# Optimization experiments

Measured on AMD Instinct MI355X. Metric: run time of the kernel, lower is better.

## Reference

```python
import jax
import jax.numpy as jnp
from jax import lax
import numpy as np

D_MODEL = 1024
BATCH = 1
SEQ = 16384
DEPTH = 4

GRID_W = 64
CTX_LEN = 256
HEAD_DIM = 64
BRANCH_WIDTH = 256
N_BRANCH = 4
A_HEADS = 4
A_KV_HEADS = 2
A_GROUP = A_HEADS // A_KV_HEADS
Q_BLOCK = 128
ROPE_THETA = 10000.0
B_HEADS = 4
B_KEY_DIM = 64
B_VAL_DIM = 64
B_CHUNK = 64
C_GROUPS = 4
C_GROUP_DIM = BRANCH_WIDTH // C_GROUPS
C_WINDOWS = (2, 4, 8, 16)
D_HEADS = 4
NA_WIN_R = 8
NA_WIN_C = 16
D_FF = 2816
N_MOD = 9
EPS = 1e-6
ATTN_SCALE = HEAD_DIM ** -0.5

IN_SPLITS = (
    A_HEADS * HEAD_DIM, A_KV_HEADS * HEAD_DIM, A_KV_HEADS * HEAD_DIM,
    B_HEADS * B_KEY_DIM, B_HEADS * B_KEY_DIM, B_HEADS * B_KEY_DIM, B_HEADS * B_VAL_DIM, B_HEADS * B_VAL_DIM,
    BRANCH_WIDTH,
    D_HEADS * HEAD_DIM, D_HEADS * HEAD_DIM, D_HEADS * HEAD_DIM,
    N_BRANCH * D_MODEL,
)
IN_WIDTH = sum(IN_SPLITS)


def rmsnorm(x, g):
    xf = x.astype(jnp.float32)
    y = xf * lax.rsqrt(jnp.mean(xf * xf, axis=-1, keepdims=True) + EPS)
    return (y * g.astype(jnp.float32)).astype(x.dtype)


def modulate(x, shift, scale):
    return x * (1 + scale) + shift


def swiglu(z, wg, wu, wd):
    return (jax.nn.silu(z @ wg) * (z @ wu)) @ wd


def ffn_half(z, shift, scale, gate, norm, wg, wu, wd):
    return z + 0.5 * gate * swiglu(modulate(rmsnorm(z, norm), shift, scale), wg, wu, wd)


def rope_tables(n):
    t = jnp.arange(n, dtype=jnp.int32)
    half = HEAD_DIM // 2
    inv = 1.0 / (ROPE_THETA ** (jnp.arange(0, half, 2, dtype=jnp.float32) / half))
    ang_r = (t // GRID_W).astype(jnp.float32)[:, None] * inv
    ang_c = (t % GRID_W).astype(jnp.float32)[:, None] * inv
    tab = jnp.stack([jnp.cos(ang_r), jnp.sin(ang_r), jnp.cos(ang_c), jnp.sin(ang_c)])
    return tab[:, :, None, :]


def _rotate(x, cos, sin):
    x1, x2 = jnp.split(x, 2, axis=-1)
    return jnp.concatenate([x1 * cos - x2 * sin, x2 * cos + x1 * sin], axis=-1)


def apply_axial_rope(x, rope):
    half = HEAD_DIM // 2
    xf = x.astype(jnp.float32)
    out = jnp.concatenate([_rotate(xf[..., :half], rope[0], rope[1]),
                           _rotate(xf[..., half:], rope[2], rope[3])], axis=-1)
    return out.astype(x.dtype)


def dense_attend(q, k, v):
    s = jnp.einsum('bqhgd,bkhd->bhgqk', q, k).astype(jnp.float32) * ATTN_SCALE
    p = jax.nn.softmax(s, axis=-1).astype(v.dtype)
    return jnp.einsum('bhgqk,bkhd->bqhgd', p, v)


def gqa_mixer(q, k, v, qc, kc, vc, q_gain, k_gain, rope, with_ctx_out):
    b, t = q.shape[:2]

    def norm_heads(a, n, g):
        return rmsnorm(a.reshape(a.shape[0], a.shape[1], n, HEAD_DIM), g)

    ql = apply_axial_rope(norm_heads(q, A_HEADS, q_gain), rope)
    kl = apply_axial_rope(norm_heads(k, A_KV_HEADS, k_gain), rope)
    vl = v.reshape(b, t, A_KV_HEADS, HEAD_DIM)
    kcx = norm_heads(kc, A_KV_HEADS, k_gain)
    vcx = vc.reshape(b, vc.shape[1], A_KV_HEADS, HEAD_DIM)
    k_all = jnp.concatenate([kcx, kl], axis=1)
    v_all = jnp.concatenate([vcx, vl], axis=1)
    qb = ql.reshape(b, t // Q_BLOCK, Q_BLOCK, A_KV_HEADS, A_GROUP, HEAD_DIM)
    ob = lax.map(lambda blk: dense_attend(blk, k_all, v_all), jnp.moveaxis(qb, 1, 0))
    y = jnp.moveaxis(ob, 0, 1).reshape(b, t, BRANCH_WIDTH)
    if not with_ctx_out:
        return y, None
    qcx = norm_heads(qc, A_HEADS, q_gain).reshape(b, qc.shape[1], A_KV_HEADS, A_GROUP, HEAD_DIM)
    yc = dense_attend(qcx, kcx, vcx).reshape(b, qc.shape[1], BRANCH_WIDTH)
    return y, yc


def gla_chunk_scan(q, k, v, log_f, s0):
    b, t, h, _ = q.shape
    n = t // B_CHUNK

    def to_chunks(a):
        return a.reshape(b, n, B_CHUNK, h, a.shape[-1]).transpose(1, 0, 3, 2, 4)

    causal = jnp.tril(jnp.ones((B_CHUNK, B_CHUNK), dtype=bool))[:, :, None]

    def step(s, inp):
        qc, kc, vc, lc = inp
        cum = jnp.cumsum(lc, axis=2)
        diff = cum[:, :, :, None, :] - cum[:, :, None, :, :]
        decay = jnp.exp(jnp.where(causal, diff, -jnp.inf))
        att = jnp.einsum('bhtd,bhsd,bhtsd->bhts', qc, kc, decay)
        o = jnp.einsum('bhts,bhsv->bhtv', att, vc) + jnp.einsum('bhtd,bhdv->bhtv', qc * jnp.exp(cum), s)
        last = cum[:, :, -1:, :]
        s_new = jnp.exp(last[:, :, 0, :])[..., None] * s + jnp.einsum('bhsd,bhsv->bhdv', kc * jnp.exp(last - cum), vc)
        return s_new, o

    s_fin, o = lax.scan(step, s0, (to_chunks(q), to_chunks(k), to_chunks(v), to_chunks(log_f)))
    return o.transpose(1, 0, 3, 2, 4).reshape(b, t, h, v.shape[-1]), s_fin


def hgrn2_mixer(lat, cxt, lb, o_gain, with_ctx_out):
    def heads(a):
        return a.reshape(a.shape[0], a.shape[1], B_HEADS, -1).astype(jnp.float32)

    def gates(f_pre, lbd):
        f = lbd + (1.0 - lbd) * jax.nn.sigmoid(heads(f_pre))
        return 1.0 - f, jnp.log(f)

    ql, ffl, fbl, il, gl = lat
    qc, ffc, fbc, ic, gc = cxt
    qscale = B_KEY_DIM ** -0.5
    qlh, ilh = heads(ql) * qscale, heads(il)
    qch, ich = heads(qc) * qscale, heads(ic)
    s0 = jnp.zeros((ql.shape[0], B_HEADS, B_KEY_DIM, B_VAL_DIM), jnp.float32)
    o_lat, o_ctx = None, None
    for f_l, f_c, lbd, reverse in ((ffl, ffc, lb[0], False), (fbl, fbc, lb[1], True)):
        rev = (lambda a: jnp.flip(a, axis=1)) if reverse else (lambda a: a)
        kl, lfl = gates(f_l, lbd)
        kc, lfc = gates(f_c, lbd)
        oc, s_ctx = gla_chunk_scan(rev(qch), rev(kc), rev(ich), rev(lfc), s0)
        ol, _ = gla_chunk_scan(rev(qlh), rev(kl), rev(ilh), rev(lfl), s_ctx)
        o_lat = rev(ol) if o_lat is None else o_lat + rev(ol)
        o_ctx = rev(oc) if o_ctx is None else o_ctx + rev(oc)

    def readout(o, g):
        y = rmsnorm(o, o_gain) * jax.nn.silu(heads(g))
        return y.reshape(g.shape[0], g.shape[1], BRANCH_WIDTH).astype(g.dtype)

    y = readout(o_lat, gl)
    if not with_ctx_out:
        return y, None
    return y, readout(o_ctx, gc)


def window_mean(x, w):
    t = x.shape[1]
    xf = x.astype(jnp.float32)
    cs = jnp.concatenate([jnp.zeros_like(xf[:, :1]), lax.cumsum(xf, axis=1)], axis=1)
    pos = jnp.arange(t)
    lo = jnp.clip(pos - w // 2, 0, t)
    hi = jnp.clip(pos - w // 2 + w, 0, t)
    mean = (cs[:, hi] - cs[:, lo]) / (hi - lo).astype(jnp.float32)[None, :, None]
    return mean.astype(x.dtype)


def pool_mixer(xp, w_group, scale):
    b, t, _ = xp.shape
    xg = xp.reshape(b, t, C_GROUPS, C_GROUP_DIM)
    pooled = jnp.stack([window_mean(xg[:, :, g], w) - xg[:, :, g] for g, w in enumerate(C_WINDOWS)], axis=2)
    y = jnp.einsum('btgc,gcd->btgd', pooled, w_group).reshape(b, t, BRANCH_WIDTH)
    return y * scale


def na_mixer(q, k, v, qc, kc, vc, rel_bias, with_ctx_out):
    b, t = q.shape[:2]
    rows = t // GRID_W
    wr = min(NA_WIN_R, rows)
    wc = NA_WIN_C

    def grid(a):
        return a.reshape(b, rows, GRID_W, D_HEADS, HEAD_DIM)

    qg, kg, vg = grid(q), grid(k), grid(v)
    n_ctx = kc.shape[1]
    kcx = kc.reshape(b, n_ctx, D_HEADS, HEAD_DIM)
    vcx = vc.reshape(b, n_ctx, D_HEADS, HEAD_DIM)
    col = jnp.arange(GRID_W)
    col_idx = jnp.clip(col - wc // 2, 0, GRID_W - wc)[:, None] + jnp.arange(wc)
    dc_idx = col_idx - col[:, None] + (NA_WIN_C - 1)

    def row_block(r):
        rs = jnp.clip(r - wr // 2, 0, rows - wr)
        k_win = lax.dynamic_slice_in_dim(kg, rs, wr, axis=1)[:, :, col_idx]
        v_win = lax.dynamic_slice_in_dim(vg, rs, wr, axis=1)[:, :, col_idx]
        q_row = lax.dynamic_index_in_dim(qg, r, axis=1, keepdims=False)
        dr_idx = rs + jnp.arange(wr) - r + (NA_WIN_R - 1)
        bias = rel_bias[:, dr_idx][:, :, dc_idx]
        bias = jnp.transpose(bias, (0, 2, 1, 3)).reshape(D_HEADS, GRID_W, wr * wc).astype(jnp.float32)
        s_loc = jnp.einsum('bqhd,bwqjhd->bhqwj', q_row, k_win).reshape(b, D_HEADS, GRID_W, wr * wc)
        s_loc = s_loc.astype(jnp.float32) * ATTN_SCALE + bias
        s_ctx = jnp.einsum('bqhd,bkhd->bhqk', q_row, kcx).astype(jnp.float32) * ATTN_SCALE
        p = jax.nn.softmax(jnp.concatenate([s_ctx, s_loc], axis=-1), axis=-1).astype(v.dtype)
        p_ctx = p[..., :n_ctx]
        p_loc = p[..., n_ctx:].reshape(b, D_HEADS, GRID_W, wr, wc)
        return jnp.einsum('bhqk,bkhd->bqhd', p_ctx, vcx) + jnp.einsum('bhqwj,bwqjhd->bqhd', p_loc, v_win)

    o = lax.map(row_block, jnp.arange(rows))
    y = jnp.moveaxis(o, 0, 1).reshape(b, t, BRANCH_WIDTH)
    if not with_ctx_out:
        return y, None
    qcx = qc.reshape(b, n_ctx, D_HEADS, 1, HEAD_DIM)
    yc = dense_attend(qcx, kcx, vcx).reshape(b, n_ctx, BRANCH_WIDTH)
    return y, yc


def merge_branches(branches, gate_pre, w_branch, w_out):
    gates = jax.nn.sigmoid(gate_pre).reshape(gate_pre.shape[0], gate_pre.shape[1], N_BRANCH, D_MODEL)
    merged = gates[..., 0, :] * (branches[0] @ w_branch[0])
    for n in range(1, N_BRANCH):
        merged = merged + gates[..., n, :] * (branches[n] @ w_branch[n])
    return merged @ w_out


def token_mixing(xn, cn, w_in, a_q_norm, a_k_norm, lb, b_o_norm, c_w_group, c_scale, d_rel_bias,
                 w_branch, w_out, rope, with_ctx_out):
    offs = np.cumsum(IN_SPLITS)[:-1].tolist()
    pl = jnp.split(xn @ w_in, offs, axis=-1)
    pc = jnp.split(cn @ w_in, offs, axis=-1)
    ya, ya_c = gqa_mixer(pl[0], pl[1], pl[2], pc[0], pc[1], pc[2], a_q_norm, a_k_norm, rope, with_ctx_out)
    yb, yb_c = hgrn2_mixer(pl[3:8], pc[3:8], lb, b_o_norm, with_ctx_out)
    yp = pool_mixer(pl[8], c_w_group, c_scale)
    yd, yd_c = na_mixer(pl[9], pl[10], pl[11], pc[9], pc[10], pc[11], d_rel_bias, with_ctx_out)
    y_lat = merge_branches((ya, yb, yp, yd), pl[12], w_branch, w_out)
    if not with_ctx_out:
        return y_lat, None
    yp_c = pool_mixer(pc[8], c_w_group, c_scale)
    y_ctx = merge_branches((ya_c, yb_c, yp_c, yd_c), pc[12], w_branch, w_out)
    return y_lat, y_ctx


def setup_inputs(seed: int = 0) -> dict:
    key = jax.random.key(seed)
    ks = jax.random.split(key, 26)
    L, D = DEPTH, D_MODEL
# ... rest of the reference not shown
```

## Files before the change

kernel.hip:

```cpp
#include <hip/hip_runtime.h>
#include <hip/hip_cooperative_groups.h>
#include <cstdio>
#include <cstdint>
namespace cg = cooperative_groups;

#ifndef MK_PER_PHASE
#define MK_PER_PHASE 0
#endif

#ifndef PROBE_DBL
#define PROBE_DBL 0
#endif
#ifndef PHM
#define PHM 0xffff
#endif
#define LAS __attribute__((address_space(3)))
typedef unsigned short bf16_t;
typedef short bf16x8 __attribute__((ext_vector_type(8)));
typedef short s16x4 __attribute__((ext_vector_type(4)));
typedef float f32x4 __attribute__((ext_vector_type(4)));
typedef float f32x16 __attribute__((ext_vector_type(16)));
typedef unsigned u32x4 __attribute__((ext_vector_type(4)));
typedef unsigned u32x2 __attribute__((ext_vector_type(2)));

// ... 79 lines not shown


struct EpiSwiglu {
    static constexpr bool PERM = false;
    bf16_t* H;
    __device__ __forceinline__ void operator()(const f32x4 (&acc)[2][2][4][2], const Unit& u, int wr, int wc, int fr, int fq) const {
        const int row0 = u.pm * BM + wr * 64 + fr;
#pragma unroll
        for (int ai = 0; ai < 2; ++ai)
#pragma unroll
            for (int m = 0; m < 4; ++m) {
                bf16_t* rowp = H + (size_t)(row0 + ai * HALF + m * 16) * DFF;
#pragma unroll
                for (int bj = 0; bj < 2; ++bj) {
                    const int hid = (u.pn * 8 + bj * 4 + wc) * 16 + 4 * fq;
                    const f32x4 g = acc[ai][bj][m][0], up = acc[ai][bj][m][1];
                    u32x2 w; w.x = pk2(siluf_(g[0]) * up[0], siluf_(g[1]) * up[1]); w.y = pk2(siluf_(g[2]) * up[2], siluf_(g[3]) * up[3]);
                    *(u32x2*)(rowp + hid) = w;
                }
            }
    }
};
struct EpiResid {
    static constexpr bool PERM = false;
    float* X; const float* modl; int sel; float coef; int nkt_full; float* part; int ksh;
    __device__ __forceinline__ void operator()(const f32x4 (&acc)[2][2][4][2], const Unit& u, int wr, int wc, int fr, int fq) const {
        const float* mv = modl + (u.pm == (SEQ / BM) ? NMODV : 0) + sel * 1024;
        const int col0 = u.pn * BM + wc * 32 + 4 * fq;
        const bool split = u.nkt != nkt_full;
        float* base = split ? part + ((ptrdiff_t)(u.kt0 >> ksh) * 256 - (ptrdiff_t)u.pm * BM) * D : X;
#pragma unroll
        for (int bj = 0; bj < 2; ++bj)
#pragma unroll
            for (int n = 0; n < 2; ++n) {
                const f32x4 gv = *(const f32x4*)(mv + col0 + bj * HALF + n * 16) * coef;
#pragma unroll
                for (int ai = 0; ai < 2; ++ai)
#pragma unroll
                    for (int m = 0; m < 4; ++m) {
                        float* p = base + (size_t)(u.pm * BM + ai * HALF + wr * 64 + m * 16 + fr) * D + col0 + bj * HALF + n * 16;
                        const f32x4 dv = gv * acc[ai][bj][m][n];
                        if (split) *(f32x4*)p = dv;
                        else { const f32x4 xo = *(const f32x4*)p; *(f32x4*)p = xo + dv; }
                    }
            }
    }
};
struct EpiPlain {
    static constexpr bool PERM = true;
    bf16_t* O; int ldc;
    __device__ __forceinline__ void operator()(const f32x4 (&acc)[2][2][4][2], const Unit& u, int wr, int wc, int fr, int fq) const {
        const int row0 = u.pm * BM + wr * 64 + fr, col0 = u.pn * BM + wc * 32 + 8 * fq;
#pragma unroll
        for (int ai = 0; ai < 2; ++ai)
#pragma unroll
            for (int m = 0; m < 4; ++m) {
                bf16_t* rowp = O + (size_t)(row0 + ai * HALF + m * 16) * ldc + col0;
#pragma unroll
                for (int bj = 0; bj < 2; ++bj) {
                    const f32x4 v0 = acc[ai][bj][m][0], v1 = acc[ai][bj][m][1];
                    u32x4 w; w.x = pk2(v0[0], v0[1]); w.y = pk2(v0[2], v0[3]); w.z = pk2(v1[0], v1[1]); w.w = pk2(v1[2], v1[3]);
                    *(u32x4*)(rowp + bj * HALF) = w;
                }
            }
    }
};
struct EpiGate {
    static constexpr bool PERM = true;
    bf16_t* O; int ldc;
    __device__ __forceinline__ void operator()(const f32x4 (&acc)[2][2][4][2], const Unit& u, int wr, int wc, int fr, int fq) const {
        const int row0 = u.pm * BM + wr * 64 + fr, col0 = u.pn * BM + wc * 32 + 8 * fq;
#pragma unroll
        for (int ai = 0; ai < 2; ++ai)
#pragma unroll
            for (int m = 0; m < 4; ++m) {
                bf16_t* rowp = O + (size_t)(row0 + ai * HALF + m * 16) * ldc + col0;
#pragma unroll
                for (int bj = 0; bj < 2; ++bj) {
                    u32x4 gp = *(const u32x4*)(rowp + bj * HALF);
                    const f32x4 v0 = acc[ai][bj][m][0], v1 = acc[ai][bj][m][1];
                    gp.x = pk2(sigmoidf_(lo16(gp.x)) * v0[0], sigmoidf_(hi16(gp.x)) * v0[1]); gp.y = pk2(sigmoidf_(lo16(gp.y)) * v0[2], sigmoidf_(hi16(gp.y)) * v0[3]);
                    gp.z = pk2(sigmoidf_(lo16(gp.z)) * v1[0], sigmoidf_(hi16(gp.z)) * v1[1]); gp.w = pk2(sigmoidf_(lo16(gp.w)) * v1[2], sigmoidf_(hi16(gp.w)) * v1[3]);
                    *(u32x4*)(rowp + bj * HALF) = gp;
                    asm volatile("" ::: "memory");
                }
            }
    }
};

template <class Epi, class Sched>
__device__ __forceinline__ void gemm_phase(LAS unsigned char* lds, const Gemm g, const Sched& S, const Epi& E, const int tid) {
    const int wid = __builtin_amdgcn_readfirstlane(tid >> 6), lane = tid & 63, wr = wid >> 2, wc = wid & 3, fr = lane & 15, fq = lane >> 4;
    const int K = g.K, lda = g.lda;
    unsigned voffA[2], voffB[2];
#pragma unroll
    for (int i = 0; i < 2; ++i) { int R, C; stage_rc(tid * 16 + i * 8192, R, C); const int Rb = Epi::PERM ? ((R & ~31) + perm32(R & 31)) : R;
        voffA[i] = (unsigned)(R * lda + C) * 2u; voffB[i] = (unsigned)(Rb * K + C) * 2u; }
    const size_t kstep = (size_t)(BK * 2);
    const size_t hstepA = (size_t)HALF * lda * 2, hstepB = (size_t)HALF * K * 2;
    const size_t tstepA = 2 * hstepA, tstepB = 2 * hstepB;
    const unsigned ldsw = (unsigned)wid * 1024u;
    const int aoff = lds_byte(wr * 64 + fr, fq * 8), boff = lds_byte(wc * 32 + fr, fq * 8);
#define PG8_UA(u) ((const char*)g.A + (size_t)(u).pm * tstepA + (size_t)(((u).pn >> g.a_sh) * g.a_str) + (size_t)(u).kt0 * kstep)
#define PG8_UB(u) ((const char*)g.Bt + (size_t)(u).pn * tstepB + (size_t)(u).kt0 * kstep)
#define PG8_SA(b, h) (((b) * 2 + (h)) * HTB)
#define PG8_SB(b, h) ((4 + (b) * 2 + (h)) * HTB)
#define PG8_STAGE(bufoff, gbase, voff) do { _Pragma("unroll") for (int _i = 0; _i < 2; ++_i) \
        __builtin_amdgcn_global_load_lds((const unsigned*)((const char*)(gbase) + (voff)[_i]), (LAS unsigned*)(lds + (bufoff) + ldsw + _i * 8192), 16, 0, 0); } while (0)
#define PG8_LDA(dst, b, h) do { _Pragma("unroll") for (int m = 0; m < 4; ++m) _Pragma("unroll") for (int k = 0; k < 2; ++k) dst[m][k] = *(const LAS bf16x8*)(lds + PG8_SA(b, h) + aoff + m * 2048 + k * 1024); } while (0)
#define PG8_LDB(dst, b, h) do { _Pragma("unroll") for (int n = 0; n < 2; ++n) _Pragma("unroll") for (int k = 0; k < 2; ++k) dst[n][k] = *(const LAS bf16x8*)(lds + PG8_SB(b, h) + boff + n * 2048 + k * 1024); } while (0)
#define PG8_MMA(ai, bj, At, Bt) do { __builtin_amdgcn_s_setprio(1); _Pragma("unroll") for (int m = 0; m < 4; ++m) _Pragma("unroll") for (int n = 0; n < 2; ++n) _Pragma("unroll") for (int k = 0; k < 2; ++k) \
        acc[ai][bj][m][n] = __builtin_amdgcn_mfma_f32_16x16x32_bf16(Bt[n][k], At[m][k], acc[ai][bj][m][n], 0, 0, 0); __builtin_amdgcn_s_setprio(0); } while (0)
#define PG8_WAIT_V(n) asm volatile("s_waitcnt vmcnt(" #n ")" ::: "memory")
#define PG8_WAIT_L(n) asm volatile("s_waitcnt lgkmcnt(" #n ")" ::: "memory")
#define PG8_BAR __builtin_amdgcn_s_barrier()
#define PG8_SCHED __builtin_amdgcn_sched_barrier(0)
    Unit cur, nxt; int ui = 0;
    if (!S.next(0, cur)) return;
    f32x4 acc[2][2][4][2];
#pragma unroll
    for (int a = 0; a < 2; ++a)
#pragma unroll
        for (int b = 0; b < 2; ++b)
#pragma unroll
            for (int m = 0; m < 4; ++m)
#pragma unroll
                for (int n = 0; n < 2; ++n) acc[a][b][m][n] = (f32x4){0.f, 0.f, 0.f, 0.f};
    bf16x8 At[4][2], B0[2][2], B1[2][2];
    const char* cA = PG8_UA(cur); const char* cB = PG8_UB(cur);
    PG8_STAGE(PG8_SB(0, 0), cB, voffB); PG8_STAGE(PG8_SB(0, 1), cB + hstepB, voffB); PG8_STAGE(PG8_SA(0, 0), cA, voffA); PG8_STAGE(PG8_SA(0, 1), cA + hstepA, voffA);
    if (wr == 1) PG8_BAR;
    PG8_WAIT_V(2); PG8_BAR;
    PG8_STAGE(PG8_SB(1, 0), cB + kstep, voffB); PG8_STAGE(PG8_SA(1, 0), cA + kstep, voffA); PG8_STAGE(PG8_SB(1, 1), cB + hstepB + kstep, voffB);
    PG8_WAIT_V(6); PG8_BAR;
    for (;;) {
        const bool has_next = S.next(ui + 1, nxt);
        const char* nA = has_next ? PG8_UA(nxt) : cA; const char* nB = has_next ? PG8_UB(nxt) : cB;
        const int nt = cur.nkt;
#pragma unroll 1
        for (int t = 0; t < nt; t += 2) {
            const bool last = (t == nt - 2);
            const char* a1 = cA + (size_t)(t + 1) * kstep;
            const char* a2 = last ? nA : cA + (size_t)(t + 2) * kstep; const char* b2 = last ? nB : cB + (size_t)(t + 2) * kstep;
            const char* a3 = a2 + kstep; const char* b3 = b2 + kstep;
            PG8_LDB(B0, 0, 0); PG8_LDB(B1, 0, 1); PG8_SCHED; PG8_LDA(At, 0, 0); PG8_STAGE(PG8_SA(1, 1), a1 + hstepA, voffA);
            PG8_WAIT_V(8); PG8_WAIT_L(0); PG8_BAR; PG8_MMA(0, 0, At, B0); PG8_MMA(0, 1, At, B1); PG8_BAR; PG8_SCHED;
            PG8_LDA(At, 0, 1); PG8_STAGE(PG8_SB(0, 0), b2, voffB); PG8_STAGE(PG8_SB(0, 1), b2 + hstepB, voffB); PG8_STAGE(PG8_SA(0, 0), a2, voffA);
            PG8_WAIT_V(8); PG8_WAIT_L(0); PG8_BAR; PG8_MMA(1, 0, At, B0); PG8_MMA(1, 1, At, B1); PG8_BAR; PG8_SCHED;
            PG8_LDB(B0, 1, 0); PG8_LDB(B1, 1, 1); PG8_SCHED; PG8_LDA(At, 1, 0); PG8_STAGE(PG8_SA(0, 1), a2 + hstepA, voffA);
            PG8_WAIT_V(8); PG8_WAIT_L(0); PG8_BAR; PG8_MMA(0, 0, At, B0); PG8_MMA(0, 1, At, B1); PG8_BAR; PG8_SCHED;
            PG8_LDA(At, 1, 1); PG8_STAGE(PG8_SB(1, 0), b3, voffB); PG8_STAGE(PG8_SB(1, 1), b3 + hstepB, voffB); PG8_STAGE(PG8_SA(1, 0), a3, voffA);
            PG8_WAIT_V(8); PG8_WAIT_L(0); PG8_BAR; PG8_MMA(1, 0, At, B0); PG8_MMA(1, 1, At, B1); PG8_BAR; PG8_SCHED;
        }
        if (wr == 0) PG8_BAR;
        E(acc, cur, wr, wc, fr, fq);
        if (!has_next) break;
#pragma unroll
        for (int a = 0; a < 2; ++a)
#pragma unroll
            for (int b = 0; b < 2; ++b)
#pragma unroll
                for (int m = 0; m < 4; ++m)
#pragma unroll
                    for (int n = 0; n < 2; ++n) acc[a][b][m][n] = (f32x4){0.f, 0.f, 0.f, 0.f};
        cur = nxt; cA = nA; cB = nB; ++ui;
        if (wr == 1) PG8_BAR;
// ... 445 lines not shown
            if (__builtin_amdgcn_ballot_w64(need) != 0ull) {
                const float delta = need ? mx : 0.f;
                const float alpha = __builtin_amdgcn_exp2f(-delta);
                m += delta; l *= alpha;
#pragma unroll
                for (int r = 0; r < 16; ++r) { o0[r] *= alpha; o1[r] *= alpha; p0[r] -= delta; p1[r] -= delta; negm[r] = -m; }
            }
            float ls = 0.f;
#pragma unroll
            for (int r = 0; r < 16; ++r) { p0[r] = __builtin_amdgcn_exp2f(p0[r]); p1[r] = __builtin_amdgcn_exp2f(p1[r]); ls += p0[r] + p1[r]; }
            l += ls;
            bf16x8 pb[4];
            { u32x4 w;
              w.x = pk2(p0[0], p0[1]); w.y = pk2(p0[2], p0[3]); w.z = pk2(p0[4], p0[5]); w.w = pk2(p0[6], p0[7]); pb[0] = __builtin_bit_cast(bf16x8, w);
              w.x = pk2(p0[8], p0[9]); w.y = pk2(p0[10], p0[11]); w.z = pk2(p0[12], p0[13]); w.w = pk2(p0[14], p0[15]); pb[1] = __builtin_bit_cast(bf16x8, w);
              w.x = pk2(p1[0], p1[1]); w.y = pk2(p1[2], p1[3]); w.z = pk2(p1[4], p1[5]); w.w = pk2(p1[6], p1[7]); pb[2] = __builtin_bit_cast(bf16x8, w);
              w.x = pk2(p1[8], p1[9]); w.y = pk2(p1[10], p1[11]); w.z = pk2(p1[12], p1[13]); w.w = pk2(p1[14], p1[15]); pb[3] = __builtin_bit_cast(bf16x8, w); }
#pragma unroll
            for (int s = 0; s < 4; ++s) {
                const bf16x8 vf0 = vfr[2 * s], vf1 = vfr[2 * s + 1];
                o0 = __builtin_amdgcn_mfma_f32_32x32x16_bf16(vf0, pb[s], o0, 0, 0, 0);
                o1 = __builtin_amdgcn_mfma_f32_32x32x16_bf16(vf1, pb[s], o1, 0, 0, 0);
            }
        }
        if (j + 1 < ntiles) {
            *(LAS u32x4*)(lds + (cur ^ 1) * KB + srow * 144 + sch * 16) = kreg;
            LAS unsigned char* vp = lds + VOFF + (cur ^ 1) * VB + srow * 144 + (sch >> 1) * 32 + (sch & 1) * 8;
            *(LAS u32x2*)vp = (u32x2){vreg.x, vreg.y}; *(LAS u32x2*)(vp + 16) = (u32x2){vreg.z, vreg.w};
        }
        __syncthreads();
    }
    const float lt = xor32_sum(l), inv = 1.0f / lt;
    bf16_t* yp = Y + (size_t)(q_tok0 + q) * D + ycol + 4 * h;
#pragma unroll
    for (int g4 = 0; g4 < 4; ++g4) {
        u32x2 w0, w1;
        w0.x = pk2(o0[4 * g4] * inv, o0[4 * g4 + 1] * inv); w0.y = pk2(o0[4 * g4 + 2] * inv, o0[4 * g4 + 3] * inv);
        w1.x = pk2(o1[4 * g4] * inv, o1[4 * g4 + 1] * inv); w1.y = pk2(o1[4 * g4 + 2] * inv, o1[4 * g4 + 3] * inv);
        *(u32x2*)(yp + 8 * g4) = w0; *(u32x2*)(yp + 32 + 8 * g4) = w1;
    }
}

__device__ __forceinline__ void small_attn_phase(const Ctx& F, const Args& a, int l, int rep) {
    unsigned char* ws = a.ws;
    bf16_t* PB = (bf16_t*)(ws + WS_PB); bf16_t* Y = (bf16_t*)(ws + WS_Y);
    const bf16_t* VTA = (const bf16_t*)(ws + WS_VTA); const bf16_t* VTD = (const bf16_t*)(ws + WS_VTD);
    float* GS = (float*)(ws + WS_XN); const float* HA = (const float*)(ws + WS_HA);
    const int w = F.wave;
    const int nscan = F.G >= 128 ? 64 : 0;
    const int nwork = F.G - nscan;
    for (int it = (nscan ? F.bid - nwork : F.bid); rep == 0 && it >= 0 && it < 64; it += (nscan ? 64 : F.G)) {
        const int dh = it >> 3, dblk = it & 7, d = dblk * 8 + (F.tid >> 6), v = F.tid & 63;
        float S = 0.f;
        for (int c0 = 0; c0 < NCHUNK; c0 += 20) {
            float gq[20], aq[20];
#pragma unroll
            for (int j = 0; j < 20; ++j) { const size_t u = (size_t)((dh >> 2) * NCHUNK + c0 + j) * 4 + (dh & 3); gq[j] = GS[u * 4096 + d * 64 + v]; aq[j] = HA[u * 64 + d]; }
#pragma unroll
            for (int j = 0; j < 20; ++j) { const size_t u = (size_t)((dh >> 2) * NCHUNK + c0 + j) * 4 + (dh & 3); GS[u * 4096 + d * 64 + v] = S; S = aq[j] * S + gq[j]; }
        }
    }
    if (nscan && F.bid >= nwork) return;
    for (int u = F.bid; u < 256 + 8; u += nwork) {
        if (u < 256) {
            const int head = u & 3, rg = u >> 2, r = 4 * rg + (w >> 1);
            const int rs0 = min(max(4 * rg - 4, 0), 248), rs3 = min(max(4 * rg + 3 - 4, 0), 248);
            attn_unit<true>(F.lds, PB, VTD + (size_t)head * 64 * NTOK, Y, 64 * r + 32 * (w & 1), C_DQ + 64 * head, C_DK + 64 * head, 768 + 64 * head, 4 + (rs3 + 8 - rs0), 64 * rs0,
                            ATT_SCALE * LOG2E, r, rs0, 32 * (w & 1), in_ptr(18) + ((size_t)l * 4 + head) * 465, F.tid);
        } else if (u < 260) { const int uu = u - 256, kvh = uu & 1, t128 = uu >> 1, hq = 2 * kvh + (w >> 2);
            attn_unit<false>(F.lds, PB, VTA + (size_t)kvh * 64 * NTOK, Y, SEQ + t128 * 128 + 32 * (w & 3), C_AQ + 64 * hq, C_AK + 64 * kvh, 64 * hq, 4, 0, 1.0f, 0, 0, 0, nullptr, F.tid);
        } else { const int head = u - 260;
            attn_unit<true>(F.lds, PB, VTD + (size_t)head * 64 * NTOK, Y, SEQ + 32 * w, C_DQ + 64 * head, C_DK + 64 * head, 768 + 64 * head, 4, 0, ATT_SCALE * LOG2E, 0, 0, 0, in_ptr(18) + ((size_t)l * 4 + head) * 465, F.tid);
        }
    }
}
__device__ __forceinline__ void attn_phase(const Ctx& F, const Args& a, int l) {
    unsigned char* ws = a.ws;
    bf16_t* PB = (bf16_t*)(ws + WS_PB); bf16_t* Y = (bf16_t*)(ws + WS_Y);
    const bf16_t* VTA = (const bf16_t*)(ws + WS_VTA);
    const int w = F.wave;
    for (int u = F.bid; u < 256; u += F.G) {
        const int kvh = u & 1, t128 = u >> 1, hq = 2 * kvh + (w >> 2);
        attn_unit<false>(F.lds, PB, VTA + (size_t)kvh * 64 * NTOK, Y, t128 * 128 + 32 * (w & 3), C_AQ + 64 * hq, C_AK + 64 * kvh, 64 * hq, 4 + SEQ / 64, 0, 1.0f, 0, 0, 0, nullptr, F.tid);
    }
}

__device__ __forceinline__ void sum4_phase(const Ctx& F, const bf16_t* PB, bf16_t* MG) {
    for (int i = F.bid * 512 + F.tid; i < NTOK * 128; i += F.G * 512) {
        const int row = i >> 7, c8 = (i & 127) * 8;
        const bf16_t* zp = PB + (size_t)row * INW + C_GATE + c8;
        const u32x4 a = *(const u32x4*)zp, b = *(const u32x4*)(zp + 1024), c = *(const u32x4*)(zp + 2048), d = *(const u32x4*)(zp + 3072);
        u32x4 o;
        o.x = pk2((lo16(a.x) + lo16(b.x)) + (lo16(c.x) + lo16(d.x)), (hi16(a.x) + hi16(b.x)) + (hi16(c.x) + hi16(d.x)));
        o.y = pk2((lo16(a.y) + lo16(b.y)) + (lo16(c.y) + lo16(d.y)), (hi16(a.y) + hi16(b.y)) + (hi16(c.y) + hi16(d.y)));
        o.z = pk2((lo16(a.z) + lo16(b.z)) + (lo16(c.z) + lo16(d.z)), (hi16(a.z) + hi16(b.z)) + (hi16(c.z) + hi16(d.z)));
        o.w = pk2((lo16(a.w) + lo16(b.w)) + (lo16(c.w) + lo16(d.w)), (hi16(a.w) + hi16(b.w)) + (hi16(c.w) + hi16(d.w)));
        *(u32x4*)(MG + (size_t)row * D + c8) = o;
    }
}

__device__ __forceinline__ void hgrn_out_phase(const Ctx& F, const Args& a, int l) {
    unsigned char* ws = a.ws;
    const bf16_t* PB = (const bf16_t*)(ws + WS_PB); bf16_t* Y = (bf16_t*)(ws + WS_Y);
    const float* GS = (const float*)(ws + WS_XN);
    constexpr int WREG = 18432, TP = 144;
    const int lane = F.lane, dir = F.wave >> 2, wi = F.wave & 3, q_ = lane & 31, h = lane >> 5;
    LAS unsigned char* TQ = F.lds + F.wave * WREG;
    LAS unsigned char* TK = TQ + 9216;
    LAS float* ob = (LAS float*)TQ;
    const LAS float* ob_f = (const LAS float*)(F.lds + wi * WREG);
    const LAS float* ob_b = (const LAS float*)(F.lds + (wi + 4) * WREG);
    const float og = in_ptr(15)[l * 64 + lane];
    for (int it0 = 4 * F.bid; it0 < NCHUNK * 4; it0 += 4 * F.G) {
        const int it = it0 + wi;
        const int head = it & 3, jc = it >> 2;
        const int rb = jc < 256 ? 64 * jc : SEQ + 64 * (jc - 256);
        {
            const int c = dir == 0 ? (jc < 256 ? 4 + jc : jc - 256) : (jc < 256 ? 4 + 255 - jc : 3 - (jc - 256));
            const float lb = lb_val(in_ptr(14), l, dir, head * 64 + lane);
            const int colf = (dir ? C_BFB : C_BFF) + head * 64 + lane, colq = C_BQ + head * 64 + lane;
            float fv[64]; float ref = 0.f;
#pragma unroll
            for (int t = 0; t < 64; ++t) {
                const float pre = bf2f(PB[(size_t)(rb + (dir ? 63 - t : t)) * INW + colf]);
                const float f = lb + (1.0f - lb) * sigmoidf_(pre);
                fv[t] = f;
                if (t < 32) ref += __logf(f);
            }
            unsigned qh[32]; float cum = 0.f, qh_prev = 0.f;
#pragma unroll
            for (int t = 0; t < 64; ++t) {
                const float qv = bf2f(PB[(size_t)(rb + (dir ? 63 - t : t)) * INW + colq]) * 0.125f;
                cum += __logf(fv[t]);
                const float qt = qv * __expf(fminf(cum - ref, 80.f));
                const float kt = (1.0f - fv[t]) * __expf(fminf(ref - cum, 80.f));
                const float qhv = qv * __expf(cum);
                *(LAS bf16_t*)(TQ + t * TP + 2 * lane) = (bf16_t)f2bf(qt);
                *(LAS bf16_t*)(TK + t * TP + 2 * lane) = (bf16_t)f2bf(kt);
                if (t & 1) qh[t >> 1] = pk2(qh_prev, qhv); else qh_prev = qhv;
            }
            asm volatile("s_waitcnt lgkmcnt(0)" ::: "memory");
            __builtin_amdgcn_wave_barrier();
            f32x16 a00, a01, a11;
#pragma unroll
            for (int r = 0; r < 16; ++r) { a00[r] = 0.f; a01[r] = 0.f; a11[r] = 0.f; }
#pragma unroll
            for (int k = 0; k < 4; ++k) {
                const bf16x8 ka0 = *(const LAS bf16x8*)(TK + q_ * TP + (16 * k + 8 * h) * 2), ka1 = *(const LAS bf16x8*)(TK + (32 + q_) * TP + (16 * k + 8 * h) * 2);
                const bf16x8 qb0 = *(const LAS bf16x8*)(TQ + q_ * TP + (16 * k + 8 * h) * 2), qb1 = *(const LAS bf16x8*)(TQ + (32 + q_) * TP + (16 * k + 8 * h) * 2);
                a00 = __builtin_amdgcn_mfma_f32_32x32x16_bf16(ka0, qb0, a00, 0, 0, 0);
                a01 = __builtin_amdgcn_mfma_f32_32x32x16_bf16(ka0, qb1, a01, 0, 0, 0);
                a11 = __builtin_amdgcn_mfma_f32_32x32x16_bf16(ka1, qb1, a11, 0, 0, 0);
            }
#pragma unroll
            for (int r = 0; r < 16; ++r) { const bool ok = (8 * (r >> 2) + 4 * h + (r & 3)) <= q_; a00[r] = ok ? a00[r] : 0.f; a11[r] = ok ? a11[r] : 0.f; }
            bf16x8 p00[2], p01[2], p11[2];
#pragma unroll
            for (int k = 0; k < 2; ++k) { u32x4 w;
                w.x = pk2(a00[8 * k], a00[8 * k + 1]); w.y = pk2(a00[8 * k + 2], a00[8 * k + 3]); w.z = pk2(a00[8 * k + 4], a00[8 * k + 5]); w.w = pk2(a00[8 * k + 6], a00[8 * k + 7]); p00[k] = __builtin_bit_cast(bf16x8, w);
                w.x = pk2(a01[8 * k], a01[8 * k + 1]); w.y = pk2(a01[8 * k + 2], a01[8 * k + 3]); w.z = pk2(a01[8 * k + 4], a01[8 * k + 5]); w.w = pk2(a01[8 * k + 6], a01[8 * k + 7]); p01[k] = __builtin_bit_cast(bf16x8, w);
                w.x = pk2(a11[8 * k], a11[8 * k + 1]); w.y = pk2(a11[8 * k + 2], a11[8 * k + 3]); w.z = pk2(a11[8 * k + 4], a11[8 * k + 5]); w.w = pk2(a11[8 * k + 6], a11[8 * k + 7]); p11[k] = __builtin_bit_cast(bf16x8, w); }
            asm volatile("s_waitcnt lgkmcnt(0)" ::: "memory");
            __builtin_amdgcn_wave_barrier();
#pragma unroll
            for (int t2 = 0; t2 < 32; ++t2) { *(LAS bf16_t*)(TQ + (2 * t2) * TP + 2 * lane) = (bf16_t)(qh[t2] & 0xffffu); *(LAS bf16_t*)(TQ + (2 * t2 + 1) * TP + 2 * lane) = (bf16_t)(qh[t2] >> 16); }
            f32x16 o[2][2];
// ... 117 lines not shown
            __builtin_amdgcn_fence(__ATOMIC_ACQUIRE, "agent");
            xb_add(&bar[XB_XGEN(b.x)], 1u);
            asm volatile("s_waitcnt vmcnt(0)" ::: "memory");
        } else {
            XB_SPIN(xb_ld(&bar[XB_XGEN(b.x)]) == gen, bar);
            __builtin_amdgcn_fence(__ATOMIC_ACQUIRE, "agent");
            asm volatile("s_waitcnt vmcnt(0)" ::: "memory");
        }
    }
    __syncthreads();
}

__device__ __forceinline__ Ctx relaunder(Ctx F) {
    int t = F.tid; asm volatile("" : "+v"(t));
    F.tid = t; F.lane = t & 63; F.wave = __builtin_amdgcn_readfirstlane(t >> 6); F.gw = F.bid * 8 + F.wave;
    return F;
}
__global__ void __launch_bounds__(512, 2) mk_fwd(Args args) {
    extern __shared__ __attribute__((aligned(16))) unsigned char lds_raw[];
    cg::grid_group grid = cg::this_grid();
    unsigned char* ws = args.ws;
    float* X = (float*)(ws + WS_X); bf16_t* XN = (bf16_t*)(ws + WS_XN); bf16_t* PB = (bf16_t*)(ws + WS_PB); bf16_t* Y = (bf16_t*)(ws + WS_Y);
    const int wave0 = __builtin_amdgcn_readfirstlane(threadIdx.x >> 6);
    volatile LAS unsigned* bar_st = (volatile LAS unsigned*)((LAS unsigned char*)lds_raw + (LDS_BYTES - 256));
    if (threadIdx.x < 2) bar_st[threadIdx.x] = 0u;
    __syncthreads();
    const XcdBarrier xbar = xcd_barrier_post((unsigned*)args.ws, bar_st);
    for (int ph = args.ph_lo; ph < args.ph_hi; ++ph) {
        unsigned z_; asm volatile("v_mov_b32 %0, 0" : "=v"(z_));
        const int lane_ = (int)__builtin_amdgcn_mbcnt_hi(~0u, __builtin_amdgcn_mbcnt_lo(~0u, z_)); int bid_ = blockIdx.x;
        asm volatile("" : "+s"(bid_));
        const int tid_ = wave0 * 64 + lane_;
        Ctx F0;
        F0.lds = (LAS unsigned char*)lds_raw;
        F0.tid = tid_; F0.lane = F0.tid & 63; F0.wave = wave0;
        F0.G = gridDim.x; F0.bid = bid_; F0.gw = F0.bid * 8 + F0.wave; F0.ngw = F0.G * 8;
        int nrep = 1;
        if (PROBE_DBL) { const int sp_ = (ph - 1) % NSUB;
            if (ph == 0) nrep = (PROBE_DBL & 1) ? 2 : 1;
            else if (ph == NPHASE - 1) nrep = (PROBE_DBL & 64) ? 2 : 1;
            else if (sp_ == 0 || sp_ == 3 || sp_ == 11) nrep = (PROBE_DBL & 2) ? 2 : 1;
            else if (sp_ == 1 || sp_ == 12) nrep = (PROBE_DBL & 4) ? 2 : 1;
            else if (sp_ == 4) nrep = (PROBE_DBL & 8) ? 2 : 1;
            else if (sp_ == 2 || sp_ == 13) nrep = (PROBE_DBL & 1024) ? 2 : 1;
            else if (sp_ == 10) nrep = (PROBE_DBL & 2048) ? 2 : 1;
            else if (sp_ == 5) nrep = (PROBE_DBL & 256) ? 2 : 1;
            else if (sp_ == 6) nrep = (PROBE_DBL & 512) ? 2 : 1;
            else if (sp_ == 7) nrep = (PROBE_DBL & 16) ? 2 : 1;
            }
        for (int rep = 0; rep < nrep; ++rep) {
        if (ph == 0) { if (PHM & 1) { const Ctx F = relaunder(F0); phase0(F, args); } }
        else if (ph == NPHASE - 1) { if (PHM & 2) { const Ctx F = relaunder(F0); final_norm_phase(F, X, in_ptr(25), args.out); } }
        else {
            const int l = (ph - 1) / NSUB, sp = (ph - 1) % NSUB;
            const float* modl = (const float*)(ws + WS_MOD) + (size_t)l * 2 * NMODV;
            const bf16_t* WL = (const bf16_t*)(ws + WS_W) + (size_t)l * LAYER_W;
            if ((PHM & 4) && sp == 0) { const Ctx F = relaunder(F0); norm_phase(F, X, in_ptr(6) + l * D, modl, 0, 1, XN, (const float*)(ws + WS_PART), l > 0 ? 11 : 0); }
            else if ((PHM & 4) && sp == 3) { const Ctx F = relaunder(F0); norm_phase(F, X, in_ptr(10) + l * D, modl, 3, 4, XN, (const float*)(ws + WS_PART), 11); }
            else if ((PHM & 4) && sp == 11) { const Ctx F = relaunder(F0); norm_phase(F, X, in_ptr(21) + l * D, modl, 6, 7, XN, (const float*)(ws + WS_PART), 8); }
            else if ((PHM & 8) && (sp == 1 || sp == 12)) {
                const Ctx F = relaunder(F0);
                pg8::Gemm g{XN, WL + (sp == 1 ? O_WGU1 : O_WGU2), NTOK, 2 * DFF, D, D, 30, 0}; pg8::StaticOrder S; S.init(NTOK, 2 * DFF, D, F.G, F.bid);
                pg8::EpiSwiglu E{PB};
                pg8::gemm_phase<pg8::EpiSwiglu, pg8::StaticOrder>(F.lds, g, S, E, F.tid);
            } else if ((PHM & 16) && (sp == 2 || sp == 13)) {
                const Ctx F = relaunder(F0);
                pg8::Gemm g{PB, WL + (sp == 2 ? O_WD1 : O_WD2), NTOK, D, DFF, DFF, 30, 0}; pg8::ResidOrder S; S.init(DFF, 11, F.G, F.bid);
                pg8::EpiResid E{X, modl, sp == 2 ? 2 : 8, rep == 0 ? 0.5f : 0.0f, DFF / 64, (float*)(ws + WS_PART), 2};
                pg8::gemm_phase<pg8::EpiResid, pg8::ResidOrder>(F.lds, g, S, E, F.tid);
            } else if ((PHM & 32) && sp == 4) {
                const Ctx F = relaunder(F0);
                pg8::Gemm g{XN, WL + O_WIN, NTOK, INW, D, D, 30, 0}; pg8::StaticOrder S; S.init(NTOK, INW, D, F.G, F.bid);
                pg8::EpiPlain E{PB, INW};
                pg8::gemm_phase<pg8::EpiPlain, pg8::StaticOrder>(F.lds, g, S, E, F.tid);
            } else if ((PHM & 64) && sp == 5) { { const Ctx F = relaunder(F0); prep_h1_phase(F.lds, ws, in_ptr(14), l, F.tid, F.bid, F.G); } { const Ctx F = relaunder(F0); prep_pool_phase(F, args, l); } { const Ctx F = relaunder(F0); prep_qkv_phase(F, args, l, rep); } }
            else if ((PHM & 128) && sp == 6) { const Ctx F = relaunder(F0); small_attn_phase(F, args, l, rep); }
            else if ((PHM & 128) && sp == 7) {
                { const Ctx F = relaunder(F0); attn_phase(F, args, l); }
                __syncthreads();
                if (PHM & 256) { const Ctx F = relaunder(F0); hgrn_out_phase(F, args, l); }
            }
            else if ((PHM & 512) && sp == 8) {
                const Ctx F = relaunder(F0);
                pg8::Gemm g{Y, WL + O_WB, NTOK, 4096, 256, D, 2, 512}; pg8::StaticOrder S; S.init(NTOK, 4096, 256, F.G, F.bid);
                pg8::EpiGate E{PB + C_GATE, INW};
                pg8::gemm_phase<pg8::EpiGate, pg8::StaticOrder>(F.lds, g, S, E, F.tid);
            } else if ((PHM & 1024) && sp == 9) { const Ctx F = relaunder(F0); sum4_phase(F, PB, XN); }
            else if ((PHM & 1024) && sp == 10) {
                const Ctx F = relaunder(F0);
                pg8::Gemm g{XN, WL + O_WO4, NTOK, D, D, D, 30, 0}; pg8::ResidOrder S; S.init(D, 8, F.G, F.bid);
                pg8::EpiResid E{X, modl, 5, rep == 0 ? 1.0f : 0.0f, D / 64, (float*)(ws + WS_PART), 1};
                pg8::gemm_phase<pg8::EpiResid, pg8::ResidOrder>(F.lds, g, S, E, F.tid);
            }
        }
        }
        if (ph + 1 < args.ph_hi) { if (ph == 0) grid.sync(); else xcd_barrier(xbar); if (PROBE_DBL & 128) xcd_barrier(xbar); }
    }
}

extern "C" void kernel_launch(void* const* d_in, const int* in_sizes, int n_in, void* d_out, int out_size, void* d_ws, size_t ws_size, hipStream_t stream) {
    static int grid = 0;
    if (grid == 0) {
        if (n_in != 26 || in_sizes[0] != SEQ * D || out_size != SEQ * D || ws_size < WS_END) {
            fprintf(stderr, "kernel_launch: unexpected shapes (n_in %d, in0 %d, out %d, ws %zu, need %zu); nothing launched\n", n_in, n_in > 0 ? in_sizes[0] : -1, out_size, ws_size, (size_t)WS_END); grid = -1; return; }
        int dev = 0, cus = 0, per_cu = 0;
        hipGetDevice(&dev); hipDeviceGetAttribute(&cus, hipDeviceAttributeMultiprocessorCount, dev);
        if (hipFuncSetAttribute((const void*)mk_fwd, hipFuncAttributeMaxDynamicSharedMemorySize, LDS_BYTES) != hipSuccess) { fprintf(stderr, "kernel_launch: hipFuncSetAttribute failed\n"); grid = -1; return; }
        if (hipOccupancyMaxActiveBlocksPerMultiprocessor(&per_cu, (const void*)mk_fwd, 512, LDS_BYTES) != hipSuccess || per_cu < 1) { fprintf(stderr, "kernel_launch: occupancy query says %d blocks per CU\n", per_cu); per_cu = 1; }
        (void)hipGetLastError();
        grid = cus * (per_cu > 1 ? 1 : per_cu);
        if (grid <= 0) grid = 256;
    }
    if (grid < 0) return;
    if (hipMemsetAsync(d_ws, 0, 16384, stream) != hipSuccess) { fprintf(stderr, "kernel_launch: hipMemsetAsync failed\n"); return; }
    Args a{};
    for (int i = 0; i < 26; ++i) a.in[i] = (const float*)d_in[i];
    a.out = (float*)d_out; a.ws = (unsigned char*)d_ws;
#if MK_PER_PHASE
    for (int ph = 0; ph < NPHASE; ++ph) { a.ph_lo = ph; a.ph_hi = ph + 1; hipLaunchKernelGGL(mk_fwd, dim3(grid), dim3(512), LDS_BYTES, stream, a); }
#else
    a.ph_lo = 0; a.ph_hi = NPHASE;
    void* kargs[] = {&a};
    hipError_t e = hipLaunchCooperativeKernel((const void*)mk_fwd, dim3(grid), dim3(512), kargs, LDS_BYTES, stream);
    if (e != hipSuccess) fprintf(stderr, "kernel_launch: cooperative launch failed: %s (grid %d)\n", hipGetErrorString(e), grid);
#endif
}
```

Measured before the change: 7.242 ms.

## Fuse branch-sum into gated branch-projection GEMM epilogue with ordered accumulation

The branch projection GEMM epilogue now applies the sigmoid gate and accumulates the four branch outputs directly into the merged buffer. A new schedule orders the tiles so each CTA handles a latent row-block's four branches sequentially. Context rows, whose tiles could be spread across CTAs, write fp32 partials that a small ctxsum phase then reduces. This removes the separate gated-output write plus the sum4 reread of 4×1024 columns per token. In exchange the sum is now done in bf16 across branches, and correctness depends on the schedule keeping each latent row-block's branches in order on a single CTA.

```diff
diff --git a/kernel.hip b/kernel.hip
--- a/kernel.hip
+++ b/kernel.hip
@@ -185,6 +185,51 @@
                     gp.x = pk2(sigmoidf_(lo16(gp.x)) * v0[0], sigmoidf_(hi16(gp.x)) * v0[1]); gp.y = pk2(sigmoidf_(lo16(gp.y)) * v0[2], sigmoidf_(hi16(gp.y)) * v0[3]);
                     gp.z = pk2(sigmoidf_(lo16(gp.z)) * v1[0], sigmoidf_(hi16(gp.z)) * v1[1]); gp.w = pk2(sigmoidf_(lo16(gp.w)) * v1[2], sigmoidf_(hi16(gp.w)) * v1[3]);
                     *(u32x4*)(rowp + bj * HALF) = gp;
+                    asm volatile("" ::: "memory");
+                }
+            }
+    }
+};
+
+struct ZOrder {
+    int G, c, nch4;
+    __host__ __device__ void init(int G_, int c_) { G = G_; c = c_; nch4 = c_ < 256 ? 4 * ((256 - c_ + G_ - 1) / G_) : 0; }
+    __host__ __device__ bool next(int i, Unit& u) const {
+        const bool lat = i < nch4; const int j = i - nch4, L = j * G + c, T = (i >> 2) * G + c;
+        const int b = lat ? (i & 3) : (L >> 2), pnp = lat ? (T & 3) : (L & 3);
+        u.pm = lat ? (T >> 2) : SEQ / BM; u.pn = b * 4 + pnp; u.kt0 = 0; u.nkt = 4;
+        return lat || (L < 16);
+    }
+};
+struct EpiGateAcc {
+    static constexpr bool PERM = true;
+    const bf16_t* Gp; int ldg; bf16_t* MG; float* part;
+    __device__ __forceinline__ void operator()(const f32x4 (&acc)[2][2][4][2], const Unit& u, int wr, int wc, int fr, int fq) const {
+        const int b = u.pn >> 2, pnp = u.pn & 3;
+        const int rloc = wr * 64 + fr, colg = u.pn * BM + wc * 32 + 8 * fq, colm = pnp * BM + wc * 32 + 8 * fq;
+        const bool ctx = u.pm == SEQ / BM;
+#pragma unroll
+        for (int ai = 0; ai < 2; ++ai)
+#pragma unroll
+            for (int m = 0; m < 4; ++m) {
+                const int rl = rloc + ai * HALF + m * 16;
+                const bf16_t* gp_ = Gp + (size_t)(u.pm * BM + rl) * ldg + colg;
+#pragma unroll
+                for (int bj = 0; bj < 2; ++bj) {
+                    const u32x4 gp = *(const u32x4*)(gp_ + bj * HALF);
+                    const f32x4 v0 = acc[ai][bj][m][0], v1 = acc[ai][bj][m][1];
+                    f32x4 z0 = {sigmoidf_(lo16(gp.x)) * v0[0], sigmoidf_(hi16(gp.x)) * v0[1], sigmoidf_(lo16(gp.y)) * v0[2], sigmoidf_(hi16(gp.y)) * v0[3]};
+                    f32x4 z1 = {sigmoidf_(lo16(gp.z)) * v1[0], sigmoidf_(hi16(gp.z)) * v1[1], sigmoidf_(lo16(gp.w)) * v1[2], sigmoidf_(hi16(gp.w)) * v1[3]};
+                    if (ctx) {
+                        float* pp = part + ((size_t)(b * 256 + rl)) * D + colm + bj * HALF;
+                        *(f32x4*)pp = z0; *(f32x4*)(pp + 4) = z1;
+                    } else {
+                        bf16_t* mp = MG + (size_t)(u.pm * BM + rl) * D + colm + bj * HALF;
+                        if (b != 0) { const u32x4 pv = *(const u32x4*)mp;
+                            z0 += (f32x4){lo16(pv.x), hi16(pv.x), lo16(pv.y), hi16(pv.y)}; z1 += (f32x4){lo16(pv.z), hi16(pv.z), lo16(pv.w), hi16(pv.w)}; }
+                        u32x4 w; w.x = pk2(z0[0], z0[1]); w.y = pk2(z0[2], z0[3]); w.z = pk2(z1[0], z1[1]); w.w = pk2(z1[2], z1[3]);
+                        *(u32x4*)mp = w;
+                    }
                     asm volatile("" ::: "memory");
                 }
             }
@@ -796,6 +841,18 @@
     for (int u = F.bid; u < 256; u += F.G) {
         const int kvh = u & 1, t128 = u >> 1, hq = 2 * kvh + (w >> 2);
         attn_unit<false>(F.lds, PB, VTA + (size_t)kvh * 64 * NTOK, Y, t128 * 128 + 32 * (w & 3), C_AQ + 64 * hq, C_AK + 64 * kvh, 64 * hq, 4 + SEQ / 64, 0, 1.0f, 0, 0, 0, nullptr, F.tid);
+    }
+}
+
+__device__ __forceinline__ void ctxsum_phase(const Ctx& F, const float* part, bf16_t* MG) {
+    for (int i = F.bid * 512 + F.tid; i < CTX * 128; i += F.G * 512) {
+        const int r = i >> 7, c8 = (i & 127) * 8;
+        const float* p = part + (size_t)r * D + c8;
+        f32x4 a0 = *(const f32x4*)p, a1 = *(const f32x4*)(p + 4);
+#pragma unroll
+        for (int b = 1; b < 4; ++b) { a0 += *(const f32x4*)(p + (size_t)b * 256 * D); a1 += *(const f32x4*)(p + (size_t)b * 256 * D + 4); }
+        u32x4 w; w.x = pk2(a0[0], a0[1]); w.y = pk2(a0[2], a0[3]); w.z = pk2(a1[0], a1[1]); w.w = pk2(a1[2], a1[3]);
+        *(u32x4*)(MG + (size_t)(SEQ + r) * D + c8) = w;
     }
 }
 
@@ -1079,10 +1136,10 @@
             }
             else if ((PHM & 512) && sp == 8) {
                 const Ctx F = relaunder(F0);
-                pg8::Gemm g{Y, WL + O_WB, NTOK, 4096, 256, D, 2, 512}; pg8::StaticOrder S; S.init(NTOK, 4096, 256, F.G, F.bid);
-                pg8::EpiGate E{PB + C_GATE, INW};
-                pg8::gemm_phase<pg8::EpiGate, pg8::StaticOrder>(F.lds, g, S, E, F.tid);
-            } else if ((PHM & 1024) && sp == 9) { const Ctx F = relaunder(F0); sum4_phase(F, PB, XN); }
+                pg8::Gemm g{Y, WL + O_WB, NTOK, 4096, 256, D, 2, 512}; pg8::ZOrder S; S.init(F.G, F.bid);
+                pg8::EpiGateAcc E{PB + C_GATE, INW, XN, (float*)(ws + WS_PART)};
+                pg8::gemm_phase<pg8::EpiGateAcc, pg8::ZOrder>(F.lds, g, S, E, F.tid);
+            } else if ((PHM & 1024) && sp == 9) { const Ctx F = relaunder(F0); ctxsum_phase(F, (const float*)(ws + WS_PART), XN); }
             else if ((PHM & 1024) && sp == 10) {
                 const Ctx F = relaunder(F0);
                 pg8::Gemm g{XN, WL + O_WO4, NTOK, D, D, D, 30, 0}; pg8::ResidOrder S; S.init(D, 8, F.G, F.bid);
```

New measurement: 7.183 ms. Within noise of the previous version (-0.8%).
